# Kernel optimization log

Hardware: AMD Instinct MI355X
Metric: run time of the kernel (lower is better)

## Reference

```python
"""Hybrid chunk-causal streaming-encoder trunk: DEPTH post-norm (DeepNorm) residual layers.

Even layers: stick-breaking attention heads || multi-head latent attention heads (MLA, decoupled rotary key).
Odd layers : sliding-window grouped-query attention with sinks + ALiBi || forgetting attention (FoX) heads.
Each layer uses one combined input projection whose columns are split among all head groups, plus a
SiLU gate path of the full mixing width; gated head outputs are concatenated into one output projection.
x <- LayerNorm(alpha * x + mixer(x)).  16 learned meta tokens are prepended and dropped at the end.

Inputs : x (BATCH, SEQ, D_MODEL) float32 plus per-layer parameters (see setup_inputs).
Output : (BATCH, SEQ, D_MODEL).
"""
import jax, jax.numpy as jnp
from jax import lax

D_MODEL = 1024
BATCH = 8
SEQ = 4096
DEPTH = 4

CHUNK = 64
N_META = 16
Q_BLOCK = 128
HEAD_DIM = 64
SB_HEADS = 8
MLA_HEADS = 8
MLA_NOPE = 64
MLA_ROPE = 32
MLA_V = 64
MLA_Q_RANK = 256
MLA_KV_RANK = 256
ROPE_BASE = 10000.0
SWA_HEADS = 8
SWA_KV_HEADS = 2
WINDOW = 128
WINDOW_CHUNKS = WINDOW // CHUNK
BAND_BACK = WINDOW + CHUNK
FOX_HEADS = 8
FORGET_BIAS_INIT = 3.0

A_WIDTH = SB_HEADS * HEAD_DIM
B_WIDTH = MLA_HEADS * MLA_V
C_WIDTH = SWA_HEADS * HEAD_DIM
C_KV_WIDTH = SWA_KV_HEADS * HEAD_DIM
D_WIDTH = FOX_HEADS * HEAD_DIM
EVEN_WIDTH = A_WIDTH + B_WIDTH
ODD_WIDTH = C_WIDTH + D_WIDTH
EVEN_IN = 3 * A_WIDTH + MLA_Q_RANK + MLA_KV_RANK + MLA_ROPE + EVEN_WIDTH
ODD_IN = C_WIDTH + 2 * C_KV_WIDTH + 3 * D_WIDTH + FOX_HEADS + ODD_WIDTH
N_EVEN = (DEPTH + 1) // 2
N_ODD = DEPTH // 2

DN_ALPHA = (2 * DEPTH) ** 0.25
DN_BETA = (8 * DEPTH) ** -0.25
LN_EPS = 1e-5
RMS_EPS = 1e-6
NEG = -1e30


def _split(t, sizes):
    out, start = [], 0
    for w in sizes:
        out.append(t[..., start:start + w])
        start += w
    return out


def _layer_norm(x, g, b):
    xf = x.astype(jnp.float32)
    mu = jnp.mean(xf, -1, keepdims=True)
    var = jnp.mean(jnp.square(xf - mu), -1, keepdims=True)
    return ((xf - mu) * lax.rsqrt(var + LN_EPS) * g.astype(jnp.float32) + b.astype(jnp.float32)).astype(x.dtype)


def _rms_norm(x, g):
    xf = x.astype(jnp.float32)
    return (xf * lax.rsqrt(jnp.mean(xf * xf, -1, keepdims=True) + RMS_EPS) * g.astype(jnp.float32)).astype(x.dtype)


def _rope(x, pos):
    half = x.shape[-1] // 2
    inv = ROPE_BASE ** (-jnp.arange(half, dtype=jnp.float32) / half)
    ang = pos.astype(jnp.float32)[:, None] * inv[None, :]
    cos = jnp.cos(ang)[None, :, None, :]
    sin = jnp.sin(ang)[None, :, None, :]
    xf = x.astype(jnp.float32)
    x1, x2 = xf[..., :half], xf[..., half:]
    return jnp.concatenate([x1 * cos - x2 * sin, x2 * cos + x1 * sin], -1).astype(x.dtype)


def _chunk_index(pos):
    return jnp.where(pos < N_META, 0, 1 + (pos - N_META) // CHUNK)


def _alibi_slopes(n):
    return jnp.asarray([2.0 ** (-8.0 * (h + 1) / n) for h in range(n)], dtype=jnp.float32)


def _stick_breaking(q, k, v):
    n = q.shape[1]
    scale = HEAD_DIM ** -0.5
    outs = []
    for q0 in range(0, n, Q_BLOCK):
        q1 = q0 + Q_BLOCK
        z = jnp.einsum('bqhd,bkhd->bhqk', q[:, q0:q1], k[:, :q1]).astype(jnp.float32) * scale
        past = jnp.arange(q1)[None, :] < jnp.arange(q0, q1)[:, None]
        log_stay = jnp.where(past, jax.nn.log_sigmoid(-z), 0.0)
        log_after = lax.cumsum(log_stay, axis=3, reverse=True) - log_stay
        w = jnp.where(past, jnp.exp(jax.nn.log_sigmoid(z) + log_after), 0.0)
        outs.append(jnp.einsum('bhqk,bkhd->bqhd', w.astype(v.dtype), v[:, :q1]))
    return jnp.concatenate(outs, axis=1)


def _mla(q_nope, q_rope, k_nope, k_rope, v, chunk):
    n = q_nope.shape[1]
    scale = (MLA_NOPE + MLA_ROPE) ** -0.5
    outs = []
    for q0 in range(0, n, Q_BLOCK):
        q1 = q0 + Q_BLOCK
        k1 = min(n, q1 + CHUNK)
        s = (jnp.einsum('bqhd,bkhd->bhqk', q_nope[:, q0:q1], k_nope[:, :k1])
             + jnp.einsum('bqhr,bkr->bhqk', q_rope[:, q0:q1], k_rope[:, :k1])).astype(jnp.float32) * scale
        vis = chunk[None, :k1] <= chunk[q0:q1, None]
        p = jax.nn.softmax(jnp.where(vis, s, NEG), axis=-1)
        outs.append(jnp.einsum('bhqk,bkhd->bqhd', p.astype(v.dtype), v[:, :k1]))
    return jnp.concatenate(outs, axis=1)


def _swa_sinks(q, k, v, sinks, chunk):
    b, n, hq, d = q.shape
    group = SWA_HEADS // SWA_KV_HEADS
    qg = q.reshape(b, n, SWA_KV_HEADS, group, d)
    slopes = _alibi_slopes(SWA_HEADS).reshape(SWA_KV_HEADS, group)
    sink = sinks.astype(jnp.float32).reshape(SWA_KV_HEADS, group)
    scale = HEAD_DIM ** -0.5
    outs = []
    for q0 in range(0, n, Q_BLOCK):
        q1 = q0 + Q_BLOCK
        k0 = max(N_META, q0 - BAND_BACK)
        k1 = min(n, q1 + CHUNK)
        kidx = jnp.concatenate([jnp.arange(N_META), jnp.arange(k0, k1)])
        kk = jnp.concatenate([k[:, :N_META], k[:, k0:k1]], axis=1)
        vv = jnp.concatenate([v[:, :N_META], v[:, k0:k1]], axis=1)
        tq = jnp.arange(q0, q1)
        dist = jnp.abs(tq[:, None] - kidx[None, :]).astype(jnp.float32)
        s = (jnp.einsum('bqgnd,bkgd->bgnqk', qg[:, q0:q1], kk).astype(jnp.float32) * scale
             - slopes[:, :, None, None] * dist)
        ct = chunk[q0:q1][:, None]
        cs = chunk[kidx][None, :]
        vis = (cs <= ct) & ((ct - cs <= WINDOW_CHUNKS) | (kidx[None, :] < N_META))
        s = jnp.where(vis, s, NEG)
        sink_col = jnp.broadcast_to(sink[None, :, :, None, None], s.shape[:-1] + (1,))
        p = jax.nn.softmax(jnp.concatenate([s, sink_col], axis=-1), axis=-1)[..., :-1]
        o = jnp.einsum('bgnqk,bkgd->bqgnd', p.astype(v.dtype), vv)
        outs.append(o.reshape(b, q1 - q0, hq, d))
    return jnp.concatenate(outs, axis=1)


def _forgetting(q, k, v, log_f):
    n = q.shape[1]
    scale = HEAD_DIM ** -0.5
    cum = jnp.cumsum(log_f, axis=1).transpose(0, 2, 1)
    outs = []
    for q0 in range(0, n, Q_BLOCK):
        q1 = q0 + Q_BLOCK
        s = (jnp.einsum('bqhd,bkhd->bhqk', q[:, q0:q1], k[:, :q1]).astype(jnp.float32) * scale
             + cum[:, :, q0:q1, None] - cum[:, :, None, :q1])
        vis = jnp.arange(q1)[None, :] <= jnp.arange(q0, q1)[:, None]
        p = jax.nn.softmax(jnp.where(vis, s, NEG), axis=-1)
        outs.append(jnp.einsum('bhqk,bkhd->bqhd', p.astype(v.dtype), v[:, :q1]))
    return jnp.concatenate(outs, axis=1)


def _even_mixer(h, w_in, g_cq, g_ckv, w_uq, w_ukv, w_out, chunk):
    b, n, _ = h.shape
    proj = h @ w_in
    qa, ka, va, cq, ckv, kr, gate = _split(
        proj, [A_WIDTH, A_WIDTH, A_WIDTH, MLA_Q_RANK, MLA_KV_RANK, MLA_ROPE, EVEN_WIDTH])
    heads = lambda t, nh: t.reshape(b, n, nh, -1)
    o_a = _stick_breaking(heads(qa, SB_HEADS), heads(ka, SB_HEADS), heads(va, SB_HEADS))
    pos = jnp.arange(n)
    q = (_rms_norm(cq, g_cq) @ w_uq).reshape(b, n, MLA_HEADS, MLA_NOPE + MLA_ROPE)
    kv = (_rms_norm(ckv, g_ckv) @ w_ukv).reshape(b, n, MLA_HEADS, MLA_NOPE + MLA_V)
    q_rope = _rope(q[..., MLA_NOPE:], pos)
    k_rope = _rope(kr[:, :, None, :], pos)[:, :, 0]
    o_b = _mla(q[..., :MLA_NOPE], q_rope, kv[..., :MLA_NOPE], k_rope, kv[..., MLA_NOPE:], chunk)
    mixed = jnp.concatenate([o_a.reshape(b, n, A_WIDTH), o_b.reshape(b, n, B_WIDTH)], axis=-1)
    return (mixed * jax.nn.silu(gate)) @ w_out


def _odd_mixer(h, w_in, b_forget, sinks, w_out, chunk):
    b, n, _ = h.shape
    proj = h @ w_in
    qc, kc, vc, qd, kd, vd, fz, gate = _split(
        proj, [C_WIDTH, C_KV_WIDTH, C_KV_WIDTH, D_WIDTH, D_WIDTH, D_WIDTH, FOX_HEADS, ODD_WIDTH])
    heads = lambda t, nh: t.reshape(b, n, nh, -1)
    o_c = _swa_sinks(heads(qc, SWA_HEADS), heads(kc, SWA_KV_HEADS), heads(vc, SWA_KV_HEADS), sinks, chunk)
    log_f = jax.nn.log_sigmoid(fz.astype(jnp.float32) + b_forget.astype(jnp.float32))
    o_d = _forgetting(heads(qd, FOX_HEADS), heads(kd, FOX_HEADS), heads(vd, FOX_HEADS), log_f)
    mixed = jnp.concatenate([o_c.reshape(b, n, C_WIDTH), o_d.reshape(b, n, D_WIDTH)], axis=-1)
    return (mixed * jax.nn.silu(gate)) @ w_out


def setup_inputs(seed: int = 0) -> dict:
    key = jax.random.key(seed)
    ks = jax.random.split(key, 15)
    nrm = lambda k, shape, scale: jax.random.normal(k, shape, jnp.float32) * scale
    return {
        'x': nrm(ks[0], (BATCH, SEQ, D_MODEL), 1.0),
        'meta_tokens': nrm(ks[1], (N_META, D_MODEL), 1.0),
        'w_in_even': nrm(ks[2], (N_EVEN, D_MODEL, EVEN_IN), D_MODEL ** -0.5),
        'g_cq': 1.0 + nrm(ks[3], (N_EVEN, MLA_Q_RANK), 0.02),
        'g_ckv': 1.0 + nrm(ks[4], (N_EVEN, MLA_KV_RANK), 0.02),
        'w_uq': nrm(ks[5], (N_EVEN, MLA_Q_RANK, MLA_HEADS * (MLA_NOPE + MLA_ROPE)), MLA_Q_RANK ** -0.5),
        'w_ukv': nrm(ks[6], (N_EVEN, MLA_KV_RANK, MLA_HEADS * (MLA_NOPE + MLA_V)), MLA_KV_RANK ** -0.5),
        'w_out_even': nrm(ks[7], (N_EVEN, EVEN_WIDTH, D_MODEL), DN_BETA * EVEN_WIDTH ** -0.5),
        'w_in_odd': nrm(ks[8], (N_ODD, D_MODEL, ODD_IN), D_MODEL ** -0.5),
        'b_forget': FORGET_BIAS_INIT + nrm(ks[9], (N_ODD, FOX_HEADS), 0.1),
        'sink_logits': nrm(ks[10], (N_ODD, SWA_HEADS), 0.5),
        'w_out_odd': nrm(ks[11], (N_ODD, ODD_WIDTH, D_MODEL), DN_BETA * ODD_WIDTH ** -0.5),
        'ln_gain': 1.0 + nrm(ks[12], (DEPTH, D_MODEL), 0.02),
        'ln_bias': nrm(ks[13], (DEPTH, D_MODEL), 0.02),
    }


def reference(x, meta_tokens, w_in_even, g_cq, g_ckv, w_uq, w_ukv, w_out_even,
              w_in_odd, b_forget, sink_logits, w_out_odd, ln_gain, ln_bias):
    b, s, d = x.shape
    n = s + N_META
    n_pad = -(-n // Q_BLOCK) * Q_BLOCK
    h = jnp.concatenate([jnp.broadcast_to(meta_tokens[None].astype(x.dtype), (b, N_META, d)), x,
                         jnp.zeros((b, n_pad - n, d), x.dtype)], axis=1)
    chunk = _chunk_index(jnp.arange(n_pad))
    for layer in range(DEPTH):
        i = layer // 2
        if layer % 2 == 0:
            y = _even_mixer(h, w_in_even[i], g_cq[i], g_ckv[i], w_uq[i], w_ukv[i], w_out_even[i], chunk)
        else:
            y = _odd_mixer(h, w_in_odd[i], b_forget[i], sink_logits[i], w_out_odd[i], chunk)
        h = _layer_norm(DN_ALPHA * h + y, ln_gain[layer], ln_bias[layer])
    return h[:, N_META:N_META + s]
```

## Files before the change

kernel.hip:

```cpp
#include <hip/hip_runtime.h>
#include <hip/hip_cooperative_groups.h>
#include <cstdio>
#include <cstdint>
namespace cg = cooperative_groups;
#ifndef REP_GEMM
#define REP_GEMM 1
#endif
#ifndef REP_ATTN
#define REP_ATTN 1
#endif
#ifndef REP_LN
#define REP_LN 1
#endif
#ifndef REP_PREP
#define REP_PREP 1
#endif

#define LAS __attribute__((address_space(3)))
typedef unsigned short bf16_t;
typedef short bf16x8 __attribute__((ext_vector_type(8)));
typedef short s16x4 __attribute__((ext_vector_type(4)));
typedef float f32x4 __attribute__((ext_vector_type(4)));
typedef float f32x16 __attribute__((ext_vector_type(16)));
typedef unsigned u32x2 __attribute__((ext_vector_type(2)));
typedef unsigned u32x4 __attribute__((ext_vector_type(4)));

constexpr int DM = 1024, NB = 8, SEQ = 4096, NMETA = 16;
constexpr int POFF = 48;
constexpr int LPAD = 4160;
constexpr int T = NB * LPAD;
constexpr int NMT = T / 256;
constexpr int NIN = 3328;
constexpr int SRC_EVEN_IN = 3104, SRC_ODD_IN = 3336;
constexpr int NUNIT_SEQ = LPAD / 32;
constexpr float LOG2E = 1.4426950408889634f;
constexpr float DN_ALPHA = 1.681792830507429f;
constexpr float NEGB = -1e30f;

constexpr int E_GATE = 2048, E_KR = 3072, O_GATE = 2304;

constexpr size_t SZ_H = (size_t)T * DM * 4, SZ_HB = (size_t)T * DM * 2, SZ_PROJ = (size_t)T * NIN * 2, SZ_QM = (size_t)T * 768 * 2;
constexpr size_t OFF_H = 0, OFF_HB = OFF_H + SZ_H, OFF_PROJ = OFF_HB + SZ_HB, OFF_QM = OFF_PROJ + SZ_PROJ, OFF_W = OFF_QM + SZ_QM;
constexpr size_t SZ_WIN = (size_t)NIN * DM * 2, SZ_WUQ = 768 * 256 * 2, SZ_WUKV = 1024 * 256 * 2, SZ_WOUT = (size_t)DM * DM * 2;
constexpr size_t OFF_WINE = OFF_W, OFF_WUQ = OFF_WINE + 2 * SZ_WIN, OFF_WUKV = OFF_WUQ + 2 * SZ_WUQ, OFF_WOUTE = OFF_WUKV + 2 * SZ_WUKV,
                 OFF_WINO = OFF_WOUTE + 2 * SZ_WOUT, OFF_WOUTO = OFF_WINO + 2 * SZ_WIN, OFF_SSQ = OFF_WOUTO + 2 * SZ_WOUT;
constexpr size_t SZ_SSQ = (size_t)4 * T * 4;
constexpr size_t OFF_LCUM = OFF_SSQ + SZ_SSQ, SZ_LCUM = (size_t)NB * 8 * LPAD * 4;
constexpr size_t OFF_UTOT = OFF_LCUM + SZ_LCUM, SZ_UTOT = (size_t)NB * 8 * 256 * 4;
constexpr size_t OFF_ROPE = OFF_UTOT + SZ_UTOT, SZ_ROPE = (size_t)LPAD * 16 * 8;
constexpr size_t OFF_BAR = OFF_ROPE + SZ_ROPE, SZ_BAR = 16384;
constexpr size_t WS_END = OFF_BAR + SZ_BAR;

struct Params {
    const float *x, *meta, *w_in_even, *g_cq, *g_ckv, *w_uq, *w_ukv, *w_out_even, *w_in_odd, *b_forget, *sinks, *w_out_odd, *ln_gain, *ln_bias;
    float* out; unsigned char* ws;
};

__device__ __forceinline__ unsigned cvtpk(float lo, float hi) { unsigned r; asm volatile("v_cvt_pk_bf16_f32 %0, %1, %2" : "=v"(r) : "v"(lo), "v"(hi)); return r; }
__device__ __forceinline__ float shx(float v, int mask, int lane) { return __int_as_float(__builtin_amdgcn_ds_bpermute((lane ^ mask) << 2, __float_as_int(v))); }
__device__ __forceinline__ int crow(int r, int hi) { return (r & 3) + 8 * (r >> 2) + 4 * hi; }
__device__ __forceinline__ float silu_f(float x) { return x / (1.f + __expf(-x)); }
__device__ __forceinline__ void store4bf(bf16_t* p, f32x4 v) { u32x2 w; w.x = cvtpk(v[0], v[1]); w.y = cvtpk(v[2], v[3]); *(u32x2*)p = w; }


#define XB_TMO      128
#define XB_XCNT(j)  (256  + 64 * (j))
#define XB_XSUB(j)  (1280 + 64 * (j))
#define XB_XGEN(j)  (2304 + 64 * (j))
#define XB_TOP      3328
#define XB_TOPGEN   3392
#define XCD_BAR_WORDS 3456
#define XB_SPIN_CAP (1u << 18)
__device__ __forceinline__ unsigned xb_ld(unsigned* p)              { return __hip_atomic_load(p, __ATOMIC_RELAXED, __HIP_MEMORY_SCOPE_AGENT); }
__device__ __forceinline__ unsigned xb_add(unsigned* p, unsigned v) { return __hip_atomic_fetch_add(p, v, __ATOMIC_RELAXED, __HIP_MEMORY_SCOPE_AGENT); }
__device__ __forceinline__ unsigned xb_xcc_id() { return (unsigned)__builtin_amdgcn_s_getreg((3 << 11) | 20) & 0xFu; }
#define XB_SPIN(cond, bar) do { unsigned _sp = 0; while (cond) { __builtin_amdgcn_s_sleep(1); \
    if ((++_sp & 255u) == 0u) { if (xb_ld(&(bar)[XB_TMO])) break; if (_sp > XB_SPIN_CAP) { atomicAdd(&(bar)[XB_TMO], 1u); break; } } } } while (0)
struct XcdBarrier { unsigned* bar; unsigned x; volatile LAS unsigned* st; };
__device__ __forceinline__ XcdBarrier xcd_barrier_post(unsigned* bar, volatile LAS unsigned* st) {
    XcdBarrier b; b.bar = bar; b.x = xb_xcc_id(); b.st = st;
    if (threadIdx.x == 0) (void)xb_add(&bar[XB_XCNT(b.x)], 1u);
    return b;
}
__device__ __forceinline__ void xcd_barrier_complete(unsigned* bar, unsigned x, unsigned& nloc, unsigned& nx) {
    const unsigned G = gridDim.x * gridDim.y * gridDim.z;
// ... 141 lines not shown
    int tid_e = threadIdx.x; asm volatile("" : "+v"(tid_e));
    const int e_wid = tid_e >> 6, e_lane = tid_e & 63; const int e_wr = e_wid >> 2, e_wc = e_wid & 3, e_fr = e_lane & 15, e_fq = e_lane >> 4;
    Epi ep; ep.dst = (bf16_t*)(ws + OFF_PROJ); ep.ldd = NIN; ep.aux = nullptr; ep.rope = (const float2*)(ws + OFF_ROPE); ep.fac = 1.f; ep.tr = TR_NONE;
    if (kind == GK_IN_EVEN) {
        if (pn < 2) { ep.tr = TR_SCALE; ep.fac = 0.125f; }
        else if (pn == 6 || pn == 7) { ep.tr = TR_SSQ; ep.aux = (float*)(ws + OFF_SSQ) + (size_t)(li * 2 + (pn - 6)) * T; }
        else if (pn >= 8 && pn < 12) ep.tr = TR_SILU;
        else if (pn == 12) ep.tr = TR_ROPEKR;
    } else if (kind == GK_IN_ODD) {
        if (pn < 2 || pn == 3 || pn == 4) { ep.tr = TR_SCALE; ep.fac = 0.125f * LOG2E; }
        else if (pn >= 9) ep.tr = TR_SILU;
    } else if (kind == GK_UPQ) {
        ep.tr = TR_UPQ; ep.fac = 0.10206207261596577f * LOG2E; ep.dst = (bf16_t*)(ws + OFF_QM); ep.ldd = 768; ep.aux = (float*)(ws + OFF_SSQ) + (size_t)(li * 2) * T;
    } else if (kind == GK_UPKV) {
        ep.tr = TR_UPKV; ep.fac = 1.f; ep.dst = (bf16_t*)(ws + OFF_HB); ep.ldd = 1024; ep.aux = (float*)(ws + OFF_SSQ) + (size_t)(li * 2 + 1) * T;
    } else { ep.tr = TR_OUT; ep.aux = (float*)(ws + OFF_H); }
    const int tr = ep.tr;
#pragma unroll
    for (int ai = 0; ai < 2; ++ai)
#pragma unroll
        for (int m = 0; m < 4; ++m) {
            const int row = pm * 256 + ai * 128 + e_wr * 64 + m * 16 + e_fr;
            float rs = ep.fac, ss = 0.f;
            if (tr == TR_UPQ || tr == TR_UPKV) rs = ep.fac / sqrtf(ep.aux[row] * (1.0f / 256.0f) + 1e-6f);
            const int pp = row % LPAD;
#pragma unroll
            for (int bj = 0; bj < 2; ++bj)
#pragma unroll
                for (int n = 0; n < 2; ++n) {
                    const int col = pn * 256 + bj * 128 + e_wc * 32 + n * 16 + 4 * e_fq;
                    f32x4 v = acc[ai][bj][m][n];
                    if (tr == TR_OUT) {
                        float* hp = ep.aux + (size_t)row * DM + col; f32x4 hv;
                        if (x0) {
                            hv = (f32x4){0.f, 0.f, 0.f, 0.f};
                            if (pp >= 64) hv = *(const f32x4*)(x0 + ((size_t)((row / LPAD) * SEQ + pp - 64)) * DM + col);
                            else if (pp >= POFF) hv = *(const f32x4*)(meta0 + (size_t)(pp - POFF) * DM + col);
                        } else hv = *(const f32x4*)hp;
                        if (!dry) *(f32x4*)hp = hv * DN_ALPHA + v;
                    } else {
                        if (tr == TR_SCALE || tr == TR_UPKV) v = v * rs;
                        else if (tr == TR_SILU) { v[0] = silu_f(v[0]); v[1] = silu_f(v[1]); v[2] = silu_f(v[2]); v[3] = silu_f(v[3]); }
                        else if (tr == TR_SSQ) ss += v[0] * v[0] + v[1] * v[1] + v[2] * v[2] + v[3] * v[3];
                        else if (tr == TR_ROPEKR) {
                            const int rc = col - E_KR;
                            if (rc < 32) { const float2 c0 = ep.rope[pp * 16 + (rc >> 1)], c1 = ep.rope[pp * 16 + (rc >> 1) + 1];
                                const float a0 = v[0] * c0.x - v[1] * c0.y, b0 = v[1] * c0.x + v[0] * c0.y, a1 = v[2] * c1.x - v[3] * c1.y, b1 = v[3] * c1.x + v[2] * c1.y;
                                v = (f32x4){a0, b0, a1, b1}; }
                        } else if (tr == TR_UPQ) {
                            v = v * rs; const int rc = (col % 96) - 64;
                            if (rc >= 0) { const float2 c0 = ep.rope[pp * 16 + (rc >> 1)], c1 = ep.rope[pp * 16 + (rc >> 1) + 1];
                                const float a0 = v[0] * c0.x - v[1] * c0.y, b0 = v[1] * c0.x + v[0] * c0.y, a1 = v[2] * c1.x - v[3] * c1.y, b1 = v[3] * c1.x + v[2] * c1.y;
                                v = (f32x4){a0, b0, a1, b1}; }
                        }
                        if (!(tr == TR_ROPEKR && col >= E_KR + 32)) store4bf(ep.dst + (size_t)row * ep.ldd + col, v);
                    }
                }
            if (tr == TR_SSQ) { ss += shx(ss, 16, e_lane); ss += shx(ss, 32, e_lane); if (e_fq == 0 && !dry) atomicAdd(ep.aux + row, ss); }
            SCHED;
        }
}

enum { M_SB = 0, M_MLA = 1, M_SWA = 2, M_FOX = 3 };
constexpr int ATT_FLAGS = 2 * (12288 + 8192);
constexpr int ATT_UTMP = ATT_FLAGS + 64;
constexpr int ATT_UOFF = ATT_UTMP + 544;
constexpr int ATT_CB = ATT_UOFF + 544 + 384;
#define MFMA32(a, b, c) __builtin_amdgcn_mfma_f32_32x32x16_bf16(a, b, c, 0, 0, 0)
__device__ __forceinline__ s16x4 vtr(const LAS unsigned char* p) { return __builtin_bit_cast(s16x4, __builtin_amdgcn_ds_read_tr16_b64_v4i16((LAS s16x4*)p)); }

template <int MODE>
__device__ __forceinline__ void attn_unit(const Params& P, LAS unsigned char* lds, int li, int b, int h, int qt, bool dry = false) {
    constexpr int DK = (MODE == M_MLA) ? 96 : 64, NKS = DK / 16, KBYTES = (DK / 8) * 1024, BUFB = KBYTES + 8192;
    int tid = threadIdx.x; asm volatile("" : "+v"(tid));
// ... 14 lines not shown
    else if (MODE == M_MLA) { Qp = qm + h * 96; ldq = 768; Kp = kvb + h * 128; ldk = 1024; Vp = kvb + h * 128 + 64; ldv = 1024; K2p = proj + E_KR; Op = proj + E_GATE + 512 + h * 64; }
    else if (MODE == M_SWA) { Qp = proj + h * 64; ldq = NIN; Kp = proj + 512 + (h >> 2) * 64; ldk = NIN; Vp = proj + 640 + (h >> 2) * 64; ldv = NIN; Op = proj + O_GATE + h * 64; }
    else                    { Qp = proj + 768 + h * 64; ldq = NIN; Kp = proj + 1280 + h * 64; ldk = NIN; Vp = proj + 1792 + h * 64; ldv = NIN; Op = proj + O_GATE + 512 + h * 64; }

    LAS float* cb = (LAS float*)(lds + ATT_CB);
    if (MODE == M_FOX) {
        LAS float* utmp = (LAS float*)(lds + ATT_UTMP); LAS float* uo = (LAS float*)(lds + ATT_UOFF);
        const float* utot = (const float*)(wsa + OFF_UTOT) + (size_t)(b * 8 + h) * 256;
        const float* lcum = (const float*)(wsa + OFF_LCUM) + (size_t)(b * 8 + h) * LPAD;
        if (tid < NUNIT_SEQ) utmp[tid] = utot[tid];
        __syncthreads();
        if (tid < NUNIT_SEQ) { float a = 0.f; for (int i = 0; i < tid; ++i) a += utmp[i]; uo[tid] = a; }
        __syncthreads();
        const float base = uo[q0 >> 5];
        const int kend = (q0 + 256) < LPAD ? (q0 + 256) : LPAD;
        for (int s = tid; s < kend; s += 512) cb[s] = (lcum[s] + uo[s >> 5] - base) * LOG2E;
    }
    float slope2 = 0.f, sink2 = 0.f;
    if (MODE == M_SWA) { slope2 = exp2f(-(float)(h + 1)) * LOG2E; sink2 = P.sinks[li * 8 + h] * LOG2E; }

    bf16x8 qf[NKS];
#pragma unroll
    for (int ks = 0; ks < NKS; ++ks) {
        if (wave_on) qf[ks] = *(const bf16x8*)(Qp + (rowbase + qi) * ldq + ks * 16 + hi * 8);
        else qf[ks] = (bf16x8){0, 0, 0, 0, 0, 0, 0, 0};
    }
    f32x16 o[2];
#pragma unroll
    for (int r = 0; r < 16; ++r) { o[0][r] = 0.f; o[1][r] = 0.f; }
    float mrow = NEGB, lrow = 0.f, carry = 0.f;
    bool wdone = !wave_on;

    bf16x8 kreg0, kreg1, vreg;
    kreg1 = (bf16x8){0, 0, 0, 0, 0, 0, 0, 0};
#define TILE_OF(it) ((MODE == M_SWA) ? ((it) < nband ? jmax - (it) : 0) : jmax - (it))
#define GLOAD(j) do { const size_t r_ = rowbase + (size_t)64 * (j); \
        kreg0 = *(const bf16x8*)(Kp + (r_ + lane) * ldk + wid * 8); \
        if (MODE == M_MLA && wid < 4) kreg1 = *(const bf16x8*)(K2p + (r_ + lane) * NIN + wid * 8); \
        vreg = *(const bf16x8*)(Vp + (r_ + 16 * (wid & 3) + (lane >> 2)) * ldv + (wid >> 2) * 32 + (lane & 3) * 8); } while (0)
#define LWRITE(buf) do { LAS unsigned char* b_ = lds + (buf) * BUFB; \
        *(LAS bf16x8*)(b_ + wid * 1024 + lane * 16) = kreg0; \
        if (MODE == M_MLA && wid < 4) *(LAS bf16x8*)(b_ + (8 + wid) * 1024 + lane * 16) = kreg1; \
        *(LAS bf16x8*)(b_ + KBYTES + wid * 1024 + lane * 16) = vreg; } while (0)

    GLOAD(TILE_OF(0)); LWRITE(0);
    __syncthreads();
    const int vbase = KBYTES + (4 * hi + ((lane & 15) >> 2)) * 64 + ((lane >> 4) & 1) * 32 + (lane & 3) * 8;
    for (int it = 0; it < ntiles; ++it) {
        const int j = TILE_OF(it);
        if (it + 1 < ntiles) GLOAD(TILE_OF(it + 1));
        bool act = wave_on && !wdone && (j <= cw);
        if (MODE == M_SWA) act = act && (j == 0 || j >= cw - 2);
        if (act) {
            const LAS unsigned char* kb = lds + (it & 1) * BUFB;
            f32x16 s[2];
#pragma unroll
            for (int r = 0; r < 16; ++r) { s[0][r] = 0.f; s[1][r] = 0.f; }
#pragma unroll
            for (int ks = 0; ks < NKS; ++ks) {
                const bf16x8 k0 = *(const LAS bf16x8*)(kb + (2 * ks + hi) * 1024 + r32 * 16);
                const bf16x8 k1 = *(const LAS bf16x8*)(kb + (2 * ks + hi) * 1024 + (32 + r32) * 16);
                s[0] = MFMA32(k0, qf[ks], s[0]); s[1] = MFMA32(k1, qf[ks], s[1]);
// ... 103 lines not shown
        if (MODE == M_SB) {
            const bool dn = !wave_on || (__builtin_amdgcn_ballot_w64(carry < -120.f) == ~0ull);
            wdone = dn;
            if (lane == 0) ((LAS unsigned*)(lds + ATT_FLAGS))[(it & 1) * 8 + wid] = dn ? 1u : 0u;
        }
        if (it + 1 < ntiles) LWRITE((it + 1) & 1);
        __syncthreads();
        if (MODE == M_SB) {
            const LAS unsigned* fl = (const LAS unsigned*)(lds + ATT_FLAGS) + (it & 1) * 8;
            const unsigned all = fl[0] & fl[1] & fl[2] & fl[3] & fl[4] & fl[5] & fl[6] & fl[7];
            if (all) break;
        }
    }
    __syncthreads();
    if (wave_on) {
        float inv = 1.f;
        if (MODE != M_SB) { float lt = lrow + shx(lrow, 32, lane); if (MODE == M_SWA) lt += __builtin_amdgcn_exp2f(sink2 - mrow); inv = 1.f / lt; }
        bf16_t* orow = Op + (rowbase + qi) * NIN;
#pragma unroll
        for (int db = 0; db < 2; ++db)
#pragma unroll
            for (int g = 0; g < 4; ++g) {
                bf16_t* p = orow + 32 * db + 8 * g + 4 * hi;
                const u32x2 gw = *(const u32x2*)p;
                const float g0 = __uint_as_float(gw.x << 16), g1 = __uint_as_float(gw.x & 0xffff0000u), g2 = __uint_as_float(gw.y << 16), g3 = __uint_as_float(gw.y & 0xffff0000u);
                f32x4 v = (f32x4){o[db][4 * g + 0] * inv * g0, o[db][4 * g + 1] * inv * g1, o[db][4 * g + 2] * inv * g2, o[db][4 * g + 3] * inv * g3};
                if (!dry) store4bf(p, v);
            }
    }
#undef TILE_OF
#undef GLOAD
#undef LWRITE
}

template <class CM>
__device__ __forceinline__ void convert_T(LAS unsigned char* lds, const float* src, int lds_src, bf16_t* dst, int K, int Nd, const float* kscale, CM cm) {
    LAS float* tile = (LAS float*)lds;
    const int tid = threadIdx.x, tk = K / 64, tn = Nd / 64;
    for (int t = blockIdx.x; t < tk * tn; t += gridDim.x) {
        const int k0 = (t % tk) * 64, n0 = (t / tk) * 64;
#pragma unroll
        for (int i = 0; i < 8; ++i) {
            const int kk = i * 8 + (tid >> 6), nn = tid & 63; const int sc = cm(n0 + nn);
            float v = sc >= 0 ? src[(size_t)(k0 + kk) * lds_src + sc] : 0.f;
            if (kscale) v *= kscale[k0 + kk];
            tile[kk * 65 + nn] = v;
        }
        __syncthreads();
        { const int nn = tid >> 3, kc = (tid & 7) * 8; u32x4 w;
          w.x = cvtpk(tile[(kc + 0) * 65 + nn], tile[(kc + 1) * 65 + nn]); w.y = cvtpk(tile[(kc + 2) * 65 + nn], tile[(kc + 3) * 65 + nn]);
          w.z = cvtpk(tile[(kc + 4) * 65 + nn], tile[(kc + 5) * 65 + nn]); w.w = cvtpk(tile[(kc + 6) * 65 + nn], tile[(kc + 7) * 65 + nn]);
          *(u32x4*)(dst + (size_t)(n0 + nn) * K + k0 + kc) = w; }
        __syncthreads();
    }
}
// ... 28 lines not shown
        const float inv = powf(10000.0f, -(float)i / 16.0f); const float ang = (float)pos * inv;
        float sn, cs; sincosf(ang, &sn, &cs); rope[idx] = make_float2(cs, sn);
    }
    float* ssq = (float*)(ws + OFF_SSQ);
    for (size_t idx = gtid; idx < (size_t)4 * T; idx += gn) ssq[idx] = 0.f;
}

__device__ __forceinline__ void ln_phase(const Params& P, LAS unsigned char* lds, int layer, bool fz, int fi, bool last, bool dry = false) {
    int tid = threadIdx.x; asm volatile("" : "+v"(tid));
    const int lane = tid & 63, wid = tid >> 6;
    unsigned char* ws = P.ws; asm volatile("" : "+s"(ws));
    float* H = (float*)(ws + OFF_H); bf16_t* HB = (bf16_t*)(ws + OFF_HB);
    LAS float* wfz = (LAS float*)lds;
    LAS float* lc = (LAS float*)(lds + 32768);
    LAS float* wt = (LAS float*)(lds + 32768 + 1024);
    if (fz) {
        const float* src = P.w_in_odd + (size_t)fi * DM * SRC_ODD_IN + 2304;
        for (int e = tid; e < 8192; e += 512) wfz[e] = src[(size_t)(e >> 3) * SRC_ODD_IN + (e & 7)];
        __syncthreads();
    }
    const float* gain = P.ln_gain + layer * DM; const float* bias = P.ln_bias + layer * DM;
    f32x4 gv[4], bv[4];
#pragma unroll
    for (int i = 0; i < 4; ++i) { gv[i] = *(const f32x4*)(gain + 4 * lane + 256 * i); bv[i] = *(const f32x4*)(bias + 4 * lane + 256 * i); }
    const int myhd = ((lane & 1) << 2) | (lane & 2) | ((lane >> 2) & 1);
    const float bfg = fz ? P.b_forget[fi * 8 + myhd] : 0.f;
    for (int unit = blockIdx.x; unit < T / 32; unit += gridDim.x) {
        const int row0 = unit * 32 + wid * 4;
        f32x4 v[4][4];
#pragma unroll
        for (int rr = 0; rr < 4; ++rr)
#pragma unroll
            for (int i = 0; i < 4; ++i) v[rr][i] = *(const f32x4*)(H + (size_t)(row0 + rr) * DM + 4 * lane + 256 * i);
        float s[4], q[4];
#pragma unroll
        for (int rr = 0; rr < 4; ++rr) { s[rr] = 0.f;
#pragma unroll
            for (int i = 0; i < 4; ++i) s[rr] += (v[rr][i][0] + v[rr][i][1]) + (v[rr][i][2] + v[rr][i][3]); }
#pragma unroll
        for (int o = 1; o < 64; o <<= 1)
#pragma unroll
            for (int rr = 0; rr < 4; ++rr) s[rr] += shx(s[rr], o, lane);
#pragma unroll
        for (int rr = 0; rr < 4; ++rr) { const float mu = s[rr] * (1.0f / 1024.0f); q[rr] = 0.f;
#pragma unroll
            for (int i = 0; i < 4; ++i) { v[rr][i] = v[rr][i] - mu; q[rr] += (v[rr][i][0] * v[rr][i][0] + v[rr][i][1] * v[rr][i][1]) + (v[rr][i][2] * v[rr][i][2] + v[rr][i][3] * v[rr][i][3]); } }
#pragma unroll
        for (int o = 1; o < 64; o <<= 1)
#pragma unroll
            for (int rr = 0; rr < 4; ++rr) q[rr] += shx(q[rr], o, lane);
#pragma unroll
        for (int rr = 0; rr < 4; ++rr) {
            const float rstd = 1.0f / sqrtf(q[rr] * (1.0f / 1024.0f) + 1e-5f);
#pragma unroll
            for (int i = 0; i < 4; ++i) v[rr][i] = v[rr][i] * rstd * gv[i] + bv[i];
            const int row = row0 + rr, b = row / LPAD, pp = row % LPAD;
            if (dry) { if (v[rr][0][0] == 123.456f) H[0] = 0.f; }
            else if (last) {
                if (pp >= 64) { float* op = P.out + ((size_t)(b * SEQ + pp - 64)) * DM;
#pragma unroll
                    for (int i = 0; i < 4; ++i) *(f32x4*)(op + 4 * lane + 256 * i) = v[rr][i]; }
            } else {
#pragma unroll
                for (int i = 0; i < 4; ++i) { *(f32x4*)(H + (size_t)row * DM + 4 * lane + 256 * i) = v[rr][i]; store4bf(HB + (size_t)row * DM + 4 * lane + 256 * i, v[rr][i]); }
            }
        }
        if (fz) {
            float run = 0.f;
#pragma unroll
            for (int rr = 0; rr < 4; ++rr) {
                float d[8];
#pragma unroll
                for (int hd = 0; hd < 8; ++hd) d[hd] = 0.f;
#pragma unroll
                for (int i = 0; i < 4; ++i)
#pragma unroll
                    for (int e = 0; e < 4; ++e) {
                        const LAS float* wp = wfz + (4 * lane + 256 * i + e) * 8; const f32x4 w0 = *(const LAS f32x4*)wp, w1 = *(const LAS f32x4*)(wp + 4);
                        const float y = v[rr][i][e];
                        d[0] += y * w0[0]; d[1] += y * w0[1]; d[2] += y * w0[2]; d[3] += y * w0[3]; d[4] += y * w1[0]; d[5] += y * w1[1]; d[6] += y * w1[2]; d[7] += y * w1[3];
                    }
                float e4[4], f2[2], g1;
#pragma unroll
                for (int k = 0; k < 4; ++k) { const float mine = (lane & 1) ? d[4 + k] : d[k], send = (lane & 1) ? d[k] : d[4 + k]; e4[k] = mine + shx(send, 1, lane); }
#pragma unroll
                for (int k = 0; k < 2; ++k) { const float mine = (lane & 2) ? e4[2 + k] : e4[k], send = (lane & 2) ? e4[k] : e4[2 + k]; f2[k] = mine + shx(send, 2, lane); }
                { const float mine = (lane & 4) ? f2[1] : f2[0], send = (lane & 4) ? f2[0] : f2[1]; g1 = mine + shx(send, 4, lane); }
// ... 43 lines not shown
                gemm_unit(lds, ws, even ? GK_IN_EVEN : GK_IN_ODD, li, pm, pn, rep + 1 < REP_GEMM);
            }
            if (rep + 1 < REP_GEMM) GSYNC();
        }
        GSYNC();
        if (even) {
            for (int rep = 0; rep < REP_GEMM; ++rep) {
            for (int u = bid; u < NMT * 7; u += G) {
                int kind, pm, pn;
                if (u < NMT * 3) { kind = GK_UPQ; pm = u / 3; pn = u % 3; } else { const int u2 = u - NMT * 3; kind = GK_UPKV; pm = u2 / 4; pn = u2 % 4; }
                gemm_unit(lds, ws, kind, li, pm, pn);
            }
            if (rep + 1 < REP_GEMM) GSYNC();
            }
            GSYNC();
        }
        for (int rep = 0; rep < REP_ATTN; ++rep) {
        const bool dry = rep + 1 < REP_ATTN;
        for (int r = 0; r * G < 2176; ++r) {
            const int s = r * G + ((r & 1) ? (G - 1 - bid) : bid);
            if (s >= 2176) continue;
            const bool heavy = s < 1088; const int idx = heavy ? s : s - 1088;
            const int qt = 16 - idx / 64, bh = idx % 64, b = bh >> 3, h = bh & 7;
            if (even) { if (heavy) attn_unit<M_MLA>(P, lds, li, b, h, qt, dry); else attn_unit<M_SB>(P, lds, li, b, h, qt, dry); }
            else      { if (heavy) attn_unit<M_FOX>(P, lds, li, b, h, qt, dry); else attn_unit<M_SWA>(P, lds, li, b, h, qt, dry); }
        }
        GSYNC();
        }
        for (int rep = 0; rep < REP_GEMM; ++rep) {
            TileOrder ord; ord.init(NMT, 4);
            for (int i = 0;; ++i) { int pm, pn; if (!ord.get(i * G + bid, pm, pn)) break;
                gemm_unit(lds, ws, even ? GK_OUT_EVEN : GK_OUT_ODD, li, pm, pn, rep + 1 < REP_GEMM, layer == 0 ? P.x : nullptr, layer == 0 ? P.meta : nullptr);
            }
            GSYNC();
        }
        for (int rep = 0; rep < REP_LN; ++rep) {
            ln_phase(P, lds, layer,  even,  li,  layer == 3, rep + 1 < REP_LN);
            if (rep + 1 < REP_LN) GSYNC();
        }
        if (layer < 3) GSYNC();
    }
}

extern "C" void kernel_launch(void* const* d_in, const int* in_sizes, int n_in, void* d_out, int out_size, void* d_ws, size_t ws_size, hipStream_t stream) {
    constexpr size_t kDynLds = 131072 + 16;
    static int grid_blocks = 0;
    if (!grid_blocks) {
        int dev = 0, cus = 0, per_cu = 0;
// ... 20 lines not shown
```

Measured before the change: 4.105 ms.

## Add software-pipelined attention with lazy rescaling for MLA, FoX and SWA heads

Adds a new attention routine that splits K and V staging into separate double buffers. It overlaps the next tile's QK^T score formation with the current tile's softmax and PV MFMAs, and skips inactive tiles per wave. It also applies a lazy online-softmax rescale that only adjusts the running max when a score exceeds a threshold. Separately, global loads and stores are annotated with the global address space so the compiler emits global instead of flat instructions. The aim is to hide LDS and global latency and cut rescale work, at the cost of more registers and LDS and added complexity in the mask and tail handling.

```diff
diff --git a/kernel.hip b/kernel.hip
--- a/kernel.hip
+++ b/kernel.hip
@@ -17,10 +17,12 @@
 #endif
 
 #define LAS __attribute__((address_space(3)))
+#define GAS __attribute__((address_space(1)))
 typedef unsigned short bf16_t;
 typedef short bf16x8 __attribute__((ext_vector_type(8)));
 typedef short s16x4 __attribute__((ext_vector_type(4)));
 typedef float f32x4 __attribute__((ext_vector_type(4)));
+typedef float f32x2 __attribute__((ext_vector_type(2)));
 typedef float f32x16 __attribute__((ext_vector_type(16)));
 typedef unsigned u32x2 __attribute__((ext_vector_type(2)));
 typedef unsigned u32x4 __attribute__((ext_vector_type(4)));
@@ -60,7 +62,7 @@
 __device__ __forceinline__ float shx(float v, int mask, int lane) { return __int_as_float(__builtin_amdgcn_ds_bpermute((lane ^ mask) << 2, __float_as_int(v))); }
 __device__ __forceinline__ int crow(int r, int hi) { return (r & 3) + 8 * (r >> 2) + 4 * hi; }
 __device__ __forceinline__ float silu_f(float x) { return x / (1.f + __expf(-x)); }
-__device__ __forceinline__ void store4bf(bf16_t* p, f32x4 v) { u32x2 w; w.x = cvtpk(v[0], v[1]); w.y = cvtpk(v[2], v[3]); *(u32x2*)p = w; }
+__device__ __forceinline__ void store4bf(bf16_t* p, f32x4 v) { u32x2 w; w.x = cvtpk(v[0], v[1]); w.y = cvtpk(v[2], v[3]); *(GAS u32x2*)p = w; }
 
 
 #define XB_TMO      128
@@ -248,7 +250,7 @@
         for (int m = 0; m < 4; ++m) {
             const int row = pm * 256 + ai * 128 + e_wr * 64 + m * 16 + e_fr;
             float rs = ep.fac, ss = 0.f;
-            if (tr == TR_UPQ || tr == TR_UPKV) rs = ep.fac / sqrtf(ep.aux[row] * (1.0f / 256.0f) + 1e-6f);
+            if (tr == TR_UPQ || tr == TR_UPKV) rs = ep.fac / sqrtf(*(const GAS float*)(ep.aux + row) * (1.0f / 256.0f) + 1e-6f);
             const int pp = row % LPAD;
 #pragma unroll
             for (int bj = 0; bj < 2; ++bj)
@@ -260,22 +262,22 @@
                         float* hp = ep.aux + (size_t)row * DM + col; f32x4 hv;
                         if (x0) {
                             hv = (f32x4){0.f, 0.f, 0.f, 0.f};
-                            if (pp >= 64) hv = *(const f32x4*)(x0 + ((size_t)((row / LPAD) * SEQ + pp - 64)) * DM + col);
-                            else if (pp >= POFF) hv = *(const f32x4*)(meta0 + (size_t)(pp - POFF) * DM + col);
-                        } else hv = *(const f32x4*)hp;
-                        if (!dry) *(f32x4*)hp = hv * DN_ALPHA + v;
+                            if (pp >= 64) hv = *(const GAS f32x4*)(x0 + ((size_t)((row / LPAD) * SEQ + pp - 64)) * DM + col);
+                            else if (pp >= POFF) hv = *(const GAS f32x4*)(meta0 + (size_t)(pp - POFF) * DM + col);
+                        } else hv = *(const GAS f32x4*)hp;
+                        if (!dry) *(GAS f32x4*)hp = hv * DN_ALPHA + v;
                     } else {
                         if (tr == TR_SCALE || tr == TR_UPKV) v = v * rs;
                         else if (tr == TR_SILU) { v[0] = silu_f(v[0]); v[1] = silu_f(v[1]); v[2] = silu_f(v[2]); v[3] = silu_f(v[3]); }
                         else if (tr == TR_SSQ) ss += v[0] * v[0] + v[1] * v[1] + v[2] * v[2] + v[3] * v[3];
                         else if (tr == TR_ROPEKR) {
                             const int rc = col - E_KR;
-                            if (rc < 32) { const float2 c0 = ep.rope[pp * 16 + (rc >> 1)], c1 = ep.rope[pp * 16 + (rc >> 1) + 1];
+                            if (rc < 32) { const f32x2 c0 = *(const GAS f32x2*)((const float*)ep.rope + 2 * (pp * 16 + (rc >> 1))), c1 = *(const GAS f32x2*)((const float*)ep.rope + 2 * (pp * 16 + (rc >> 1) + 1));
                                 const float a0 = v[0] * c0.x - v[1] * c0.y, b0 = v[1] * c0.x + v[0] * c0.y, a1 = v[2] * c1.x - v[3] * c1.y, b1 = v[3] * c1.x + v[2] * c1.y;
                                 v = (f32x4){a0, b0, a1, b1}; }
                         } else if (tr == TR_UPQ) {
                             v = v * rs; const int rc = (col % 96) - 64;
-                            if (rc >= 0) { const float2 c0 = ep.rope[pp * 16 + (rc >> 1)], c1 = ep.rope[pp * 16 + (rc >> 1) + 1];
+                            if (rc >= 0) { const f32x2 c0 = *(const GAS f32x2*)((const float*)ep.rope + 2 * (pp * 16 + (rc >> 1))), c1 = *(const GAS f32x2*)((const float*)ep.rope + 2 * (pp * 16 + (rc >> 1) + 1));
                                 const float a0 = v[0] * c0.x - v[1] * c0.y, b0 = v[1] * c0.x + v[0] * c0.y, a1 = v[2] * c1.x - v[3] * c1.y, b1 = v[3] * c1.x + v[2] * c1.y;
                                 v = (f32x4){a0, b0, a1, b1}; }
                         }
@@ -336,7 +338,7 @@
     bf16x8 qf[NKS];
 #pragma unroll
     for (int ks = 0; ks < NKS; ++ks) {
-        if (wave_on) qf[ks] = *(const bf16x8*)(Qp + (rowbase + qi) * ldq + ks * 16 + hi * 8);
+        if (wave_on) qf[ks] = *(const GAS bf16x8*)(Qp + (rowbase + qi) * ldq + ks * 16 + hi * 8);
         else qf[ks] = (bf16x8){0, 0, 0, 0, 0, 0, 0, 0};
     }
     f32x16 o[2];
@@ -349,9 +351,9 @@
     kreg1 = (bf16x8){0, 0, 0, 0, 0, 0, 0, 0};
 #define TILE_OF(it) ((MODE == M_SWA) ? ((it) < nband ? jmax - (it) : 0) : jmax - (it))
 #define GLOAD(j) do { const size_t r_ = rowbase + (size_t)64 * (j); \
-        kreg0 = *(const bf16x8*)(Kp + (r_ + lane) * ldk + wid * 8); \
-        if (MODE == M_MLA && wid < 4) kreg1 = *(const bf16x8*)(K2p + (r_ + lane) * NIN + wid * 8); \
-        vreg = *(const bf16x8*)(Vp + (r_ + 16 * (wid & 3) + (lane >> 2)) * ldv + (wid >> 2) * 32 + (lane & 3) * 8); } while (0)
+        kreg0 = *(const GAS bf16x8*)(Kp + (r_ + lane) * ldk + wid * 8); \
+        if (MODE == M_MLA && wid < 4) kreg1 = *(const GAS bf16x8*)(K2p + (r_ + lane) * NIN + wid * 8); \
+        vreg = *(const GAS bf16x8*)(Vp + (r_ + 16 * (wid & 3) + (lane >> 2)) * ldv + (wid >> 2) * 32 + (lane & 3) * 8); } while (0)
 #define LWRITE(buf) do { LAS unsigned char* b_ = lds + (buf) * BUFB; \
         *(LAS bf16x8*)(b_ + wid * 1024 + lane * 16) = kreg0; \
         if (MODE == M_MLA && wid < 4) *(LAS bf16x8*)(b_ + (8 + wid) * 1024 + lane * 16) = kreg1; \
@@ -501,7 +503,7 @@
 #pragma unroll
             for (int g = 0; g < 4; ++g) {
                 bf16_t* p = orow + 32 * db + 8 * g + 4 * hi;
-                const u32x2 gw = *(const u32x2*)p;
+                const u32x2 gw = *(const GAS u32x2*)p;
                 const float g0 = __uint_as_float(gw.x << 16), g1 = __uint_as_float(gw.x & 0xffff0000u), g2 = __uint_as_float(gw.y << 16), g3 = __uint_as_float(gw.y & 0xffff0000u);
                 f32x4 v = (f32x4){o[db][4 * g + 0] * inv * g0, o[db][4 * g + 1] * inv * g1, o[db][4 * g + 2] * inv * g2, o[db][4 * g + 3] * inv * g3};
                 if (!dry) store4bf(p, v);
@@ -510,6 +512,217 @@
 #undef TILE_OF
 #undef GLOAD
 #undef LWRITE
+}
+
+template <int MODE>
+__device__ __forceinline__ void attn_unit_sm(const Params& P, LAS unsigned char* lds, int li, int b, int h, int qt, bool dry = false) {
+    constexpr int DK = (MODE == M_MLA) ? 96 : 64, NKS = DK / 16, KBYTES = (DK / 8) * 1024;
+    constexpr int KB0 = 0, VB0 = 2 * KBYTES;
+    constexpr float THR = 8.0f;
+    int tid = threadIdx.x; asm volatile("" : "+v"(tid));
+    const int lane = tid & 63, r32 = lane & 31, hi = lane >> 5;
+    const int wid = __builtin_amdgcn_readfirstlane(tid >> 6);
+    unsigned char* wsa = P.ws; asm volatile("" : "+s"(wsa));
+    bf16_t* proj = (bf16_t*)(wsa + OFF_PROJ);
+    const bf16_t* qm = (const bf16_t*)(wsa + OFF_QM);
+    const bf16_t* kvb = (const bf16_t*)(wsa + OFF_HB);
+    const size_t rowbase = (size_t)b * LPAD;
+    const int q0 = qt * 256, qw0 = q0 + wid * 32, cw = qw0 >> 6, qi = qw0 + r32;
+    const bool wave_on = qw0 < LPAD;
+    const int jmax = (q0 + 255) / 64 < 64 ? (q0 + 255) / 64 : 64;
+    int nband = jmax + 1, ntiles = jmax + 1;
+    if (MODE == M_SWA) { const int jlo = (4 * qt - 2) > 1 ? (4 * qt - 2) : 1; nband = jmax - jlo + 1; ntiles = nband + 1; }
+    const bf16_t *Qp, *Kp, *Vp, *K2p = nullptr; int ldq, ldk, ldv; bf16_t* Op;
+    if (MODE == M_MLA)      { Qp = qm + h * 96; ldq = 768; Kp = kvb + h * 128; ldk = 1024; Vp = kvb + h * 128 + 64; ldv = 1024; K2p = proj + E_KR; Op = proj + E_GATE + 512 + h * 64; }
+    else if (MODE == M_SWA) { Qp = proj + h * 64; ldq = NIN; Kp = proj + 512 + (h >> 2) * 64; ldk = NIN; Vp = proj + 640 + (h >> 2) * 64; ldv = NIN; Op = proj + O_GATE + h * 64; }
+    else                    { Qp = proj + 768 + h * 64; ldq = NIN; Kp = proj + 1280 + h * 64; ldk = NIN; Vp = proj + 1792 + h * 64; ldv = NIN; Op = proj + O_GATE + 512 + h * 64; }
+
+    LAS float* cb = (LAS float*)(lds + ATT_CB);
+    if (MODE == M_FOX) {
+        LAS float* utmp = (LAS float*)(lds + ATT_UTMP); LAS float* uo = (LAS float*)(lds + ATT_UOFF);
+        const float* utot = (const float*)(wsa + OFF_UTOT) + (size_t)(b * 8 + h) * 256;
+        const float* lcum = (const float*)(wsa + OFF_LCUM) + (size_t)(b * 8 + h) * LPAD;
+        if (tid < NUNIT_SEQ) utmp[tid] = utot[tid];
+        __syncthreads();
+        if (tid < NUNIT_SEQ) { float a = 0.f; for (int i = 0; i < tid; ++i) a += utmp[i]; uo[tid] = a; }
+        __syncthreads();
+        const float base = uo[q0 >> 5];
+        const int kend = (q0 + 256) < LPAD ? (q0 + 256) : LPAD;
+        for (int s = tid; s < kend; s += 512) cb[s] = (lcum[s] + uo[s >> 5] - base) * LOG2E;
+    }
+    float slope2 = 0.f, sink2 = 0.f;
+    if (MODE == M_SWA) { slope2 = exp2f(-(float)(h + 1)) * LOG2E; sink2 = P.sinks[li * 8 + h] * LOG2E; }
+
+    bf16x8 qf[NKS];
+#pragma unroll
+    for (int ks = 0; ks < NKS; ++ks) {
+        if (wave_on) qf[ks] = *(const GAS bf16x8*)(Qp + (rowbase + qi) * ldq + ks * 16 + hi * 8);
+        else qf[ks] = (bf16x8){0, 0, 0, 0, 0, 0, 0, 0};
+    }
+    f32x16 o[2];
+#pragma unroll
+    for (int r = 0; r < 16; ++r) { o[0][r] = 0.f; o[1][r] = 0.f; }
+    float mrow = 0.f, lrow = 0.f;
+    bool first = true;
+
+    bf16x8 kreg0, kreg1, vreg;
+    kreg1 = (bf16x8){0, 0, 0, 0, 0, 0, 0, 0};
+#define TILE_OF(it) ((MODE == M_SWA) ? ((it) < nband ? jmax - (it) : 0) : jmax - (it))
+#define ACTIVE(j) (wave_on && ((j) <= cw) && (MODE != M_SWA || (j) == 0 || (j) >= cw - 2))
+#define GLOAD_K(j) do { const size_t r_ = rowbase + (size_t)64 * (j); \
+        kreg0 = *(const GAS bf16x8*)(Kp + (r_ + lane) * ldk + wid * 8); \
+        if (MODE == M_MLA && wid < 4) kreg1 = *(const GAS bf16x8*)(K2p + (r_ + lane) * NIN + wid * 8); } while (0)
+#define GLOAD_V(j) do { const size_t r_ = rowbase + (size_t)64 * (j); \
+        vreg = *(const GAS bf16x8*)(Vp + (r_ + 16 * (wid & 3) + (lane >> 2)) * ldv + (wid >> 2) * 32 + (lane & 3) * 8); } while (0)
+#define LWRITE_K(buf) do { LAS unsigned char* b_ = lds + KB0 + (buf) * KBYTES; \
+        *(LAS bf16x8*)(b_ + wid * 1024 + lane * 16) = kreg0; \
+        if (MODE == M_MLA && wid < 4) *(LAS bf16x8*)(b_ + (8 + wid) * 1024 + lane * 16) = kreg1; } while (0)
+#define LWRITE_V(buf) do { *(LAS bf16x8*)(lds + VB0 + (buf) * 8192 + wid * 1024 + lane * 16) = vreg; } while (0)
+
+    const int vbase = VB0 + (4 * hi + ((lane & 15) >> 2)) * 64 + ((lane >> 4) & 1) * 32 + (lane & 3) * 8;
+    auto form = [&](f32x16& a0, f32x16& a1, int j, int kbuf, bool masks) {
+        const float nm = -mrow;
+        const int key0 = 64 * j + 4 * hi;
+#pragma unroll
+        for (int g = 0; g < 4; ++g) {
+            f32x4 c0 = (f32x4){nm, nm, nm, nm}, c1 = c0;
+            if (MODE == M_FOX) { c0 = c0 - *(const LAS f32x4*)(cb + key0 + 8 * g); c1 = c1 - *(const LAS f32x4*)(cb + key0 + 32 + 8 * g); }
+#pragma unroll
+            for (int i = 0; i < 4; ++i) {
+                const int k0i = key0 + 8 * g + i, k1i = k0i + 32;
+                float v0 = c0[i], v1 = c1[i];
+                if (MODE == M_SWA) { v0 -= slope2 * fabsf((float)(qi - k0i)); v1 -= slope2 * fabsf((float)(qi - k1i)); }
+                a0[4 * g + i] = v0; a1[4 * g + i] = v1;
+            }
+        }
+        if (masks) {
+            if (j == 0) {
+#pragma unroll
+                for (int r = 0; r < 16; ++r) { const int key = key0 + 8 * (r >> 2) + (r & 3); if (key < POFF) a0[r] = NEGB; if (key + 32 < POFF) a1[r] = NEGB; }
+            }
+            if (MODE == M_FOX && j == cw) {
+#pragma unroll
+                for (int r = 0; r < 16; ++r) { const int key = key0 + 8 * (r >> 2) + (r & 3); if (key > qi) a0[r] = NEGB; if (key + 32 > qi) a1[r] = NEGB; }
+            }
+        }
+        const LAS unsigned char* kb = lds + KB0 + kbuf * KBYTES + hi * 1024 + r32 * 16;
+        bf16x8 kf[2 * NKS];
+#pragma unroll
+        for (int ks = 0; ks < NKS; ++ks) { kf[2 * ks] = *(const LAS bf16x8*)(kb + ks * 2048); kf[2 * ks + 1] = *(const LAS bf16x8*)(kb + ks * 2048 + 512); }
+#pragma unroll
+        for (int ks = 0; ks < NKS; ++ks) { a0 = MFMA32(kf[2 * ks], qf[ks], a0); a1 = MFMA32(kf[2 * ks + 1], qf[ks], a1); }
+    };
+    auto adjust = [&](f32x16& s0, f32x16& s1) {
+        float a = fmaxf(fmaxf(s0[0], s0[1]), s1[0]), c = fmaxf(fmaxf(s0[2], s0[3]), s1[1]); a = fmaxf(fmaxf(a, s1[2]), s1[3]);
+#pragma unroll
+        for (int r = 4; r < 16; r += 4) { a = fmaxf(fmaxf(a, s0[r]), s0[r + 1]); c = fmaxf(fmaxf(c, s0[r + 2]), s0[r + 3]); a = fmaxf(fmaxf(a, s1[r]), s1[r + 1]); c = fmaxf(fmaxf(c, s1[r + 2]), s1[r + 3]); }
+        float mx = fmaxf(a, c);
+        { auto rr = __builtin_amdgcn_permlane32_swap(__float_as_uint(mx), __float_as_uint(mx), false, false); mx = fmaxf(__uint_as_float(rr[0]), __uint_as_float(rr[1])); }
+        const bool need = first || (__builtin_amdgcn_ballot_w64(mx > THR) != 0ull);
+        if (need) {
+            const float delta = first ? mx : fmaxf(mx, 0.f);
+#pragma unroll
+            for (int r = 0; r < 16; ++r) { s0[r] -= delta; s1[r] -= delta; }
+            if (!first) {
+                const float alpha = __builtin_amdgcn_exp2f(-delta);
+                lrow *= alpha;
+#pragma unroll
+                for (int r = 0; r < 16; ++r) { o[0][r] *= alpha; o[1][r] *= alpha; }
+            }
+            mrow += delta;
+            first = false;
+        }
+    };
+    auto exp_pv = [&](f32x16& s0, f32x16& s1, int vbuf) {
+        float ps0 = 0.f, ps1 = 0.f;
+#pragma unroll
+        for (int r = 0; r < 16; ++r) { s0[r] = __builtin_amdgcn_exp2f(s0[r]); s1[r] = __builtin_amdgcn_exp2f(s1[r]); ps0 += s0[r]; ps1 += s1[r]; }
+        lrow += ps0 + ps1;
+        const LAS unsigned char* vb = lds + vbase + vbuf * 8192;
+#pragma unroll
+        for (int n = 0; n < 2; ++n)
+#pragma unroll
+            for (int sp = 0; sp < 2; ++sp) {
+                const f32x16& sv = n ? s1 : s0;
+                u32x4 pw; pw.x = cvtpk(sv[8 * sp + 0], sv[8 * sp + 1]); pw.y = cvtpk(sv[8 * sp + 2], sv[8 * sp + 3]);
+                pw.z = cvtpk(sv[8 * sp + 4], sv[8 * sp + 5]); pw.w = cvtpk(sv[8 * sp + 6], sv[8 * sp + 7]);
+                const bf16x8 pb = __builtin_bit_cast(bf16x8, pw);
+#pragma unroll
+                for (int db = 0; db < 2; ++db) {
+                    const LAS unsigned char* vp = vb + db * 4096 + (32 * n + 16 * sp) * 64;
+                    const s16x4 vlo = vtr(vp), vhi = vtr(vp + 8 * 64);
+                    const bf16x8 va = (bf16x8){vlo[0], vlo[1], vlo[2], vlo[3], vhi[0], vhi[1], vhi[2], vhi[3]};
+                    o[db] = MFMA32(va, pb, o[db]);
+                }
+            }
+    };
+
+    f32x16 sA0, sA1, sB0, sB1;
+#pragma unroll
+    for (int r = 0; r < 16; ++r) { sA0[r] = 0.f; sA1[r] = 0.f; sB0[r] = 0.f; sB1[r] = 0.f; }
+    const int nbandit = (MODE == M_SWA) ? ntiles : (ntiles < 4 ? ntiles : 4);
+    GLOAD_K(TILE_OF(0)); GLOAD_V(TILE_OF(0)); LWRITE_K(0); LWRITE_V(0);
+    __syncthreads();
+    for (int it = 0; it < nbandit; ++it) {
+        const int j = TILE_OF(it);
+        if (it + 1 < ntiles) { GLOAD_K(TILE_OF(it + 1)); GLOAD_V(TILE_OF(it + 1)); }
+        if (ACTIVE(j)) { form(sA0, sA1, j, it & 1, true); adjust(sA0, sA1); exp_pv(sA0, sA1, it & 1); }
+        if (it + 1 < ntiles) { LWRITE_K((it + 1) & 1); LWRITE_V((it + 1) & 1); }
+        __syncthreads();
+    }
+    if (MODE != M_SWA && ntiles > 4) {
+        { const int j5 = TILE_OF(5 < ntiles ? 5 : ntiles - 1); GLOAD_K(j5); }
+        form(sA0, sA1, TILE_OF(4), 0, false);
+        LWRITE_K(1);
+        __syncthreads();
+#define STEADY(it, c0, c1, n0, n1) do { \
+            const int jn2_ = TILE_OF((it) + 2 < ntiles ? (it) + 2 : ntiles - 1), jn1_ = TILE_OF((it) + 1 < ntiles ? (it) + 1 : ntiles - 1); \
+            GLOAD_K(jn2_); GLOAD_V(jn1_); \
+            adjust(c0, c1); \
+            form(n0, n1, jn1_, ((it) + 1) & 1, false); \
+            exp_pv(c0, c1, (it) & 1); \
+            LWRITE_K((it) & 1); LWRITE_V(((it) + 1) & 1); \
+            __syncthreads(); } while (0)
+        int it = 4;
+        for (; it + 2 < ntiles; it += 2) { STEADY(it, sA0, sA1, sB0, sB1); STEADY(it + 1, sB0, sB1, sA0, sA1); }
+        if (it + 1 < ntiles) {
+            STEADY(it, sA0, sA1, sB0, sB1);
+            { const int key0 = 4 * hi;
+#pragma unroll
+              for (int r = 0; r < 16; ++r) { const int key = key0 + 8 * (r >> 2) + (r & 3); if (key < POFF) sB0[r] = NEGB; if (key + 32 < POFF) sB1[r] = NEGB; } }
+            adjust(sB0, sB1); exp_pv(sB0, sB1, (it + 1) & 1);
+        } else {
+            { const int key0 = 4 * hi;
+#pragma unroll
+              for (int r = 0; r < 16; ++r) { const int key = key0 + 8 * (r >> 2) + (r & 3); if (key < POFF) sA0[r] = NEGB; if (key + 32 < POFF) sA1[r] = NEGB; } }
+            adjust(sA0, sA1); exp_pv(sA0, sA1, it & 1);
+        }
+        __syncthreads();
+#undef STEADY
+    }
+    if (wave_on) {
+        float lt = lrow;
+        { auto rr = __builtin_amdgcn_permlane32_swap(__float_as_uint(lt), __float_as_uint(lt), false, false); lt = __uint_as_float(rr[0]) + __uint_as_float(rr[1]); }
+        if (MODE == M_SWA) lt += __builtin_amdgcn_exp2f(sink2 - mrow);
+        const float inv = lt > 0.f ? 1.f / lt : 0.f;
+        bf16_t* orow = Op + (rowbase + qi) * NIN;
+#pragma unroll
+        for (int db = 0; db < 2; ++db)
+#pragma unroll
+            for (int g = 0; g < 4; ++g) {
+                bf16_t* p = orow + 32 * db + 8 * g + 4 * hi;
+                const u32x2 gw = *(const GAS u32x2*)p;
+                const float g0 = __uint_as_float(gw.x << 16), g1 = __uint_as_float(gw.x & 0xffff0000u), g2 = __uint_as_float(gw.y << 16), g3 = __uint_as_float(gw.y & 0xffff0000u);
+                f32x4 v = (f32x4){o[db][4 * g + 0] * inv * g0, o[db][4 * g + 1] * inv * g1, o[db][4 * g + 2] * inv * g2, o[db][4 * g + 3] * inv * g3};
+                if (!dry) store4bf(p, v);
+            }
+    }
+#undef TILE_OF
+#undef ACTIVE
+#undef GLOAD_K
+#undef GLOAD_V
+#undef LWRITE_K
+#undef LWRITE_V
 }
 
 template <class CM>
@@ -584,7 +797,7 @@
     const float* gain = P.ln_gain + layer * DM; const float* bias = P.ln_bias + layer * DM;
     f32x4 gv[4], bv[4];
 #pragma unroll
-    for (int i = 0; i < 4; ++i) { gv[i] = *(const f32x4*)(gain + 4 * lane + 256 * i); bv[i] = *(const f32x4*)(bias + 4 * lane + 256 * i); }
+    for (int i = 0; i < 4; ++i) { gv[i] = *(const GAS f32x4*)(gain + 4 * lane + 256 * i); bv[i] = *(const GAS f32x4*)(bias + 4 * lane + 256 * i); }
     const int myhd = ((lane & 1) << 2) | (lane & 2) | ((lane >> 2) & 1);
     const float bfg = fz ? P.b_forget[fi * 8 + myhd] : 0.f;
     for (int unit = blockIdx.x; unit < T / 32; unit += gridDim.x) {
@@ -593,7 +806,7 @@
 #pragma unroll
         for (int rr = 0; rr < 4; ++rr)
 #pragma unroll
-            for (int i = 0; i < 4; ++i) v[rr][i] = *(const f32x4*)(H + (size_t)(row0 + rr) * DM + 4 * lane + 256 * i);
+            for (int i = 0; i < 4; ++i) v[rr][i] = *(const GAS f32x4*)(H + (size_t)(row0 + rr) * DM + 4 * lane + 256 * i);
         float s[4], q[4];
 #pragma unroll
         for (int rr = 0; rr < 4; ++rr) { s[rr] = 0.f;
@@ -621,10 +834,10 @@
             else if (last) {
                 if (pp >= 64) { float* op = P.out + ((size_t)(b * SEQ + pp - 64)) * DM;
 #pragma unroll
-                    for (int i = 0; i < 4; ++i) *(f32x4*)(op + 4 * lane + 256 * i) = v[rr][i]; }
+                    for (int i = 0; i < 4; ++i) *(GAS f32x4*)(op + 4 * lane + 256 * i) = v[rr][i]; }
             } else {
 #pragma unroll
-                for (int i = 0; i < 4; ++i) { *(f32x4*)(H + (size_t)row * DM + 4 * lane + 256 * i) = v[rr][i]; store4bf(HB + (size_t)row * DM + 4 * lane + 256 * i, v[rr][i]); }
+                for (int i = 0; i < 4; ++i) { *(GAS f32x4*)(H + (size_t)row * DM + 4 * lane + 256 * i) = v[rr][i]; store4bf(HB + (size_t)row * DM + 4 * lane + 256 * i, v[rr][i]); }
             }
         }
         if (fz) {
@@ -714,8 +927,8 @@
             if (s >= 2176) continue;
             const bool heavy = s < 1088; const int idx = heavy ? s : s - 1088;
             const int qt = 16 - idx / 64, bh = idx % 64, b = bh >> 3, h = bh & 7;
-            if (even) { if (heavy) attn_unit<M_MLA>(P, lds, li, b, h, qt, dry); else attn_unit<M_SB>(P, lds, li, b, h, qt, dry); }
-            else      { if (heavy) attn_unit<M_FOX>(P, lds, li, b, h, qt, dry); else attn_unit<M_SWA>(P, lds, li, b, h, qt, dry); }
+            if (even) { if (heavy) attn_unit_sm<M_MLA>(P, lds, li, b, h, qt, dry); else attn_unit<M_SB>(P, lds, li, b, h, qt, dry); }
+            else      { if (heavy) attn_unit_sm<M_FOX>(P, lds, li, b, h, qt, dry); else attn_unit_sm<M_SWA>(P, lds, li, b, h, qt, dry); }
         }
         GSYNC();
         }
```

New measurement: 3.864 ms. 5.9% less time.
